# Kernel tuning notes

Hardware: AMD Instinct MI355X
Metric: run time of the kernel (lower is better)

Reference implementation:

```python
"""Bidirectional hybrid encoder trunk: interleaved differential-attention / short-gated-conv layers, each followed by a gated ConvFFN.
Inputs: x (BATCH, SEQ, D_MODEL) float32, positions (BATCH, SEQ) int32, stacked per-layer parameters.
Output: (BATCH, SEQ, D_MODEL) after a final RMSNorm.
"""
import math
import jax, jax.numpy as jnp
from jax import lax


D_MODEL = 1024
BATCH = 32
SEQ = 2048
DEPTH = 2

N_MIXERS = 2
N_HEADS = 8
HEAD_DIM = 64
V_DIM = 2 * HEAD_DIM
Q_BLOCK = 128
ROPE_THETA = 10000.0
CONV_WIDTH = 3
D_FF = 2816
RMS_EPS = 1e-5
N_ATTN_LAYERS = (DEPTH + N_MIXERS - 1) // N_MIXERS
N_CONV_LAYERS = (DEPTH + N_MIXERS - 2) // N_MIXERS


def rms_norm(x, g):
    xf = x.astype(jnp.float32)
    y = xf * lax.rsqrt(jnp.mean(xf * xf, axis=-1, keepdims=True) + RMS_EPS)
    return (y * g.astype(jnp.float32)).astype(x.dtype)


def dwconv3(x, w):
    xp = jnp.pad(x, ((0, 0), (1, 1), (0, 0)))
    return xp[:, :-2] * w[0] + xp[:, 1:-1] * w[1] + xp[:, 2:] * w[2]


def rotary_cos_sin(positions, dim):
    inv_freq = ROPE_THETA ** (-jnp.arange(0, dim, 2, dtype=jnp.float32) / dim)
    ang = positions.astype(jnp.float32)[..., None] * inv_freq
    return jnp.cos(ang), jnp.sin(ang)


def apply_rotary(x, cos, sin):
    x1, x2 = jnp.split(x.astype(jnp.float32), 2, axis=-1)
    c = cos[:, :, None, :]
    s = sin[:, :, None, :]
    return jnp.concatenate([x1 * c - x2 * s, x2 * c + x1 * s], axis=-1).astype(x.dtype)


def diff_attention(h, positions, w_qkv, lq1, lk1, lq2, lk2, subln_g, w_o, lambda_init):
    B, S, _ = h.shape
    q, k, v = jnp.split(h @ w_qkv, 3, axis=-1)
    q = q.reshape(B, S, 2 * N_HEADS, HEAD_DIM)
    k = k.reshape(B, S, 2 * N_HEADS, HEAD_DIM)
    v = v.reshape(B, S, N_HEADS, V_DIM)
    cos, sin = rotary_cos_sin(positions, HEAD_DIM)
    q = apply_rotary(q, cos, sin) * (HEAD_DIM ** -0.5)
    k = apply_rotary(k, cos, sin)
    q = q.reshape(B, S, N_HEADS, 2, HEAD_DIM)
    k = k.reshape(B, S, N_HEADS, 2, HEAD_DIM)
    lq1f, lk1f = lq1.astype(jnp.float32), lk1.astype(jnp.float32)
    lq2f, lk2f = lq2.astype(jnp.float32), lk2.astype(jnp.float32)
    lam = jnp.exp(jnp.sum(lq1f * lk1f)) - jnp.exp(jnp.sum(lq2f * lk2f)) + lambda_init
    nb = S // Q_BLOCK
    qb = q.reshape(B, nb, Q_BLOCK, N_HEADS, 2, HEAD_DIM).transpose(1, 0, 2, 3, 4, 5)

    def attend(q_blk):
        s = jnp.einsum('bqhcd,bkhcd->bhcqk', q_blk, k, preferred_element_type=jnp.float32)
        p = jax.nn.softmax(s, axis=-1)
        a = p[:, :, 0] - lam * p[:, :, 1]
        return jnp.einsum('bhqk,bkhe->bqhe', a.astype(v.dtype), v)

    o = lax.map(attend, qb)
    o = o.transpose(1, 0, 2, 3, 4).reshape(B, S, N_HEADS, V_DIM)
    o = rms_norm(o, subln_g) * (1.0 - lambda_init)
    return o.reshape(B, S, N_HEADS * V_DIM) @ w_o


def short_conv_mixer(h, w_in, conv_w, w_out):
    b, c, u = jnp.split(h @ w_in, 3, axis=-1)
    return (b * dwconv3(c * u, conv_w)) @ w_out


def conv_ffn(h, w_up, conv_w, conv_b, w_down):
    u = dwconv3(h @ w_up, conv_w) + conv_b
    gate, val = jnp.split(u, 2, axis=-1)
    return (jax.nn.silu(gate) * val) @ w_down


def setup_inputs(seed: int = 0) -> dict:
    key = jax.random.key(seed)
    ks = jax.random.split(key, 24)

    def nrm(k, shape, scale):
        return jax.random.normal(k, shape, dtype=jnp.float32) * scale

    NA, NC, L = N_ATTN_LAYERS, N_CONV_LAYERS, DEPTH
    x = nrm(ks[0], (BATCH, SEQ, D_MODEL), 1.0)
    positions = jnp.broadcast_to(jnp.arange(SEQ, dtype=jnp.int32), (BATCH, SEQ))
    return {
        'x': x,
        'positions': positions,
        'attn_norm_g': 1.0 + nrm(ks[1], (NA, D_MODEL), 0.02),
        'attn_w_qkv': nrm(ks[2], (NA, D_MODEL, 3 * D_MODEL), D_MODEL ** -0.5),
        'attn_lambda_q1': nrm(ks[3], (NA, HEAD_DIM), 0.1),
        'attn_lambda_k1': nrm(ks[4], (NA, HEAD_DIM), 0.1),
        'attn_lambda_q2': nrm(ks[5], (NA, HEAD_DIM), 0.1),
        'attn_lambda_k2': nrm(ks[6], (NA, HEAD_DIM), 0.1),
        'attn_subln_g': 1.0 + nrm(ks[7], (NA, V_DIM), 0.02),
        'attn_w_o': nrm(ks[8], (NA, D_MODEL, D_MODEL), D_MODEL ** -0.5),
        'conv_norm_g': 1.0 + nrm(ks[9], (NC, D_MODEL), 0.02),
        'conv_w_in': nrm(ks[10], (NC, D_MODEL, 3 * D_MODEL), D_MODEL ** -0.5),
        'conv_w': nrm(ks[11], (NC, CONV_WIDTH, D_MODEL), CONV_WIDTH ** -0.5),
        'conv_w_out': nrm(ks[12], (NC, D_MODEL, D_MODEL), D_MODEL ** -0.5),
        'ffn_norm_g': 1.0 + nrm(ks[13], (L, D_MODEL), 0.02),
        'ffn_w_up': nrm(ks[14], (L, D_MODEL, 2 * D_FF), D_MODEL ** -0.5),
        'ffn_conv_w': nrm(ks[15], (L, CONV_WIDTH, 2 * D_FF), CONV_WIDTH ** -0.5),
        'ffn_conv_b': nrm(ks[16], (L, 2 * D_FF), 0.02),
        'ffn_w_down': nrm(ks[17], (L, D_FF, D_MODEL), D_FF ** -0.5),
        'final_norm_g': 1.0 + nrm(ks[18], (D_MODEL,), 0.02),
    }


def reference(x, positions, attn_norm_g, attn_w_qkv, attn_lambda_q1, attn_lambda_k1, attn_lambda_q2, attn_lambda_k2, attn_subln_g, attn_w_o, conv_norm_g, conv_w_in, conv_w, conv_w_out, ffn_norm_g, ffn_w_up, ffn_conv_w, ffn_conv_b, ffn_w_down, final_norm_g):
    for i in range(DEPTH):
        if i % N_MIXERS == 0:
            a = i // N_MIXERS
            lambda_init = 0.8 - 0.6 * math.exp(-0.3 * i)
            h = rms_norm(x, attn_norm_g[a])
            x = x + diff_attention(h, positions, attn_w_qkv[a], attn_lambda_q1[a], attn_lambda_k1[a],
                                   attn_lambda_q2[a], attn_lambda_k2[a], attn_subln_g[a], attn_w_o[a],
                                   lambda_init)
        else:
            c = i // N_MIXERS
            h = rms_norm(x, conv_norm_g[c])
            x = x + short_conv_mixer(h, conv_w_in[c], conv_w[c], conv_w_out[c])
        h = rms_norm(x, ffn_norm_g[i])
        x = x + conv_ffn(h, ffn_w_up[i], ffn_conv_w[i], ffn_conv_b[i], ffn_w_down[i])
    return rms_norm(x, final_norm_g)
```

## Files before the change

### kernel.hip

```cpp
#include <hip/hip_runtime.h>
#include <hip/hip_cooperative_groups.h>
#include <cstdio>
#include <cstdint>
namespace pg8 {
#define PG8_LAS __attribute__((address_space(3)))
typedef unsigned short bf16_t;
typedef short bf16x8 __attribute__((ext_vector_type(8)));
typedef float f32x4 __attribute__((ext_vector_type(4)));
typedef unsigned u32x4 __attribute__((ext_vector_type(4)));
constexpr int BM = 256, BK = 64, HALF = 128, HTB = HALF * BK * 2  , STAGE_BYTES = 8 * HTB, NXCD = 8, WGM = 8;

__host__ __device__ __forceinline__ int lds_byte(int r, int c) { const int st = (r >> 4) * 2 + (c >> 5), rr = r & 15, cc = c & 31, ob = rr * 64 + cc * 2; return st * 1024 + (ob ^ (((ob >> 9) & 1) << 5)); }
__host__ __device__ __forceinline__ void stage_rc(int b, int& R, int& C) { const int st = b / 1024, sb = b % 1024, swz = sb ^ (((sb >> 9) & 1) << 5); R = (st >> 1) * 16 + swz / 64; C = (st & 1) * 32 + (swz % 64) / 2; }
__host__ __device__ __forceinline__ int perm32(int rho) { const int n = rho >> 4, i = rho & 15; return 8 * (i >> 2) + 4 * n + (i & 3); }

struct Unit { int pm, pn; };
struct Gemm { const bf16_t* A; const bf16_t* Bt; int M, N, K; };

struct StaticOrder {
    int nM, nN, nwg, G, c;
    __host__ __device__ void init(int M, int N, int G_, int c_) { nM = M / BM; nN = N / BM; nwg = nM * nN; G = G_; c = c_; }
    __host__ __device__ bool next(int i, Unit& u) const {
        const long L = (long)i * G + c; if (L >= nwg) return false;
        int wgid = (int)L; { const int q = nwg / NXCD, r = nwg % NXCD, xcd = wgid % NXCD, off = wgid / NXCD; wgid = (xcd < r ? xcd * (q + 1) : r * (q + 1) + (xcd - r) * q) + off; }
        const int nig = WGM * nN, gid = wgid / nig, fm = gid * WGM, gsz = (nM - fm) < WGM ? (nM - fm) : WGM;
        u.pm = fm + ((wgid % nig) % gsz); u.pn = (wgid % nig) / gsz; return true;
    }
    __device__ __forceinline__ void a_ready(const Unit&) const {}
    __device__ __forceinline__ void done(const Unit&) const {}
};

__device__ __forceinline__ unsigned cvt_pk_bf16(float lo, float hi) { unsigned r; asm volatile("v_cvt_pk_bf16_f32 %0, %1, %2" : "=v"(r) : "v"(lo), "v"(hi)); return r; }
typedef float f32x2 __attribute__((ext_vector_type(2)));

__device__ __forceinline__ float row_rstd(const float* ssq, int row) {
    const f32x4* p = (const f32x4*)(ssq + (size_t)row * 16);
    const f32x4 a = p[0], b = p[1], c = p[2], d = p[3];
    const float s = (((a[0] + a[1]) + (a[2] + a[3])) + ((b[0] + b[1]) + (b[2] + b[3]))) + (((c[0] + c[1]) + (c[2] + c[3])) + ((d[0] + d[1]) + (d[2] + d[3])));
    return __builtin_amdgcn_rsqf(s * (1.0f / 1024.0f) + 1e-5f);
}
struct EpiRope {
    static constexpr bool PERM = true, AFTER_DRAIN = false;
    bf16_t* Q; bf16_t* K; bf16_t* V; const float* ssq; const float* tcos; const float* tsin; float qscale;
    __device__ __forceinline__ void operator()(const f32x4 (&acc)[2][2][4][2], const Unit& u, int wr, int wc, int fr, int fq) const {
        const int t = u.pn >> 2;
        const int colt = (u.pn & 3) * BM + wc * 32 + 8 * fq;
        const int row0 = u.pm * BM + wr * 64 + fr;
        const int fi = 4 * ((wc & 1) * 4 + fq);
        if (t < 2) {
            bf16_t* base = (t == 0) ? Q : K; const float sc = (t == 0) ? qscale : 1.f;
#pragma unroll
            for (int ai = 0; ai < 2; ++ai)
#pragma unroll
                for (int m = 0; m < 4; ++m) {
                    const int row = row0 + ai * HALF + m * 16;
                    const float rs = row_rstd(ssq, row) * sc;
                    bf16_t* rowp = base + (size_t)row * 1024 + colt;
                    const f32x4 c4 = *(const f32x4*)(tcos + (size_t)row * 32 + fi), s4 = *(const f32x4*)(tsin + (size_t)row * 32 + fi);
#pragma unroll
                    for (int bj = 0; bj < 2; ++bj) {
                        const f32x4 x1 = acc[ai][bj][m][0] * rs, x2 = acc[ai][bj][m][1] * rs;
                        const f32x4 y1 = x1 * c4 - x2 * s4, y2 = x2 * c4 + x1 * s4;
                        u32x4 w; w.x = cvt_pk_bf16(y1[0], y1[1]); w.y = cvt_pk_bf16(y1[2], y1[3]); w.z = cvt_pk_bf16(y2[0], y2[1]); w.w = cvt_pk_bf16(y2[2], y2[3]);
                        *(u32x4*)(rowp + bj * HALF) = w;
                    }
                }
        } else {
#pragma unroll
            for (int ai = 0; ai < 2; ++ai)
#pragma unroll
                for (int m = 0; m < 4; ++m) {
                    const int row = row0 + ai * HALF + m * 16;
                    const float rs = row_rstd(ssq, row);
                    bf16_t* rowp = V + (size_t)row * 1024 + colt;
#pragma unroll
                    for (int bj = 0; bj < 2; ++bj) {
                        const f32x4 v0 = acc[ai][bj][m][0] * rs, v1 = acc[ai][bj][m][1] * rs;
                        u32x4 w; w.x = cvt_pk_bf16(v0[0], v0[1]); w.y = cvt_pk_bf16(v0[2], v0[3]); w.z = cvt_pk_bf16(v1[0], v1[1]); w.w = cvt_pk_bf16(v1[2], v1[3]);
                        *(u32x4*)(rowp + bj * HALF) = w;
                    }
                }
        }
    }
};
struct EpiScale {
    static constexpr bool PERM = true, AFTER_DRAIN = false;
    bf16_t* O; int ldc; const float* ssq; int row_off;
    __device__ __forceinline__ void operator()(const f32x4 (&acc)[2][2][4][2], const Unit& u, int wr, int wc, int fr, int fq) const {
        const int row0 = u.pm * BM + wr * 64 + fr, col0 = u.pn * BM + wc * 32 + 8 * fq;
#pragma unroll
        for (int ai = 0; ai < 2; ++ai)
#pragma unroll
            for (int m = 0; m < 4; ++m) {
                const int row = row0 + ai * HALF + m * 16;
                const float rs = row_rstd(ssq, row_off + row);
                bf16_t* rowp = O + (size_t)row * ldc + col0;
#pragma unroll
                for (int bj = 0; bj < 2; ++bj) {
                    const f32x4 v0 = acc[ai][bj][m][0] * rs, v1 = acc[ai][bj][m][1] * rs;
                    u32x4 w; w.x = cvt_pk_bf16(v0[0], v0[1]); w.y = cvt_pk_bf16(v0[2], v0[3]); w.z = cvt_pk_bf16(v1[0], v1[1]); w.w = cvt_pk_bf16(v1[2], v1[3]);
                    *(u32x4*)(rowp + bj * HALF) = w;
                }
            }
    }
};
struct EpiRes {
    static constexpr bool PERM = false, AFTER_DRAIN = false;
    const float* base; float* out; bf16_t* xb; float* ssq_out;
    __device__ __forceinline__ void operator()(const f32x4 (&acc)[2][2][4][2], const Unit& u, int wr, int wc, int fr, int fq) const {
        typedef unsigned u32x2v __attribute__((ext_vector_type(2)));
        const int row0 = u.pm * BM + wr * 64 + fr, col0 = u.pn * BM + wc * 32 + 4 * fq;
#pragma unroll
        for (int ai = 0; ai < 2; ++ai)
#pragma unroll
            for (int m = 0; m < 4; ++m) {
                const int row = row0 + ai * HALF + m * 16; const size_t off = (size_t)row * 1024 + col0; float ss = 0.f;
#pragma unroll
                for (int bj = 0; bj < 2; ++bj)
#pragma unroll
                    for (int n = 0; n < 2; ++n) {
                        const f32x4 bs = *(const f32x4*)(base + off + bj * HALF + n * 16);
                        const f32x4 o = bs + acc[ai][bj][m][n];
                        *(f32x4*)(out + off + bj * HALF + n * 16) = o;
                        ss += (o[0] * o[0] + o[1] * o[1]) + (o[2] * o[2] + o[3] * o[3]);
                        if (xb) { u32x2v w; w.x = cvt_pk_bf16(o[0], o[1]); w.y = cvt_pk_bf16(o[2], o[3]); *(u32x2v*)(xb + off + bj * HALF + n * 16) = w; }
                    }
                ss += __shfl_xor(ss, 16); ss += __shfl_xor(ss, 32);
                if (fq == 0) ssq_out[(size_t)row * 16 + u.pn * 4 + wc] = ss;
            }
    }
};
template <class Epi, class Sched, bool ALIGN_EPI = false, bool SP2 = false>
__device__ __forceinline__ void gemm_phase(PG8_LAS unsigned char* lds, const Gemm g, const Sched& S, const Epi& E) {
    int tid = threadIdx.x; asm volatile("" : "+v"(tid));
    const int wid = __builtin_amdgcn_readfirstlane(tid >> 6), lane = tid & 63, wr = wid >> 2, wc = wid & 3, fr = lane & 15, fq = lane >> 4;
    const int K = g.K, nt = K / BK;
    unsigned voffA[2], voffB[2];
#pragma unroll
    for (int i = 0; i < 2; ++i) { int R, C; stage_rc(tid * 16 + i * 8192, R, C); const int Rb = Epi::PERM ? ((R & ~31) + perm32(R & 31)) : R;
        voffA[i] = (unsigned)(R * K + C) * 2u; voffB[i] = (unsigned)(Rb * K + C) * 2u; }
    const size_t kstep = (size_t)(BK * 2);
    const size_t hstep = (size_t)HALF * K * 2;
    const size_t tstep = 2 * hstep;
    const unsigned ldsw = (unsigned)wid * 1024u;
    const int aoff = lds_byte(wr * 64 + fr, fq * 8), boff = lds_byte(wc * 32 + fr, fq * 8);
#define PG8_SA(b, h) (((b) * 2 + (h)) * HTB)
#define PG8_SB(b, h) ((4 + (b) * 2 + (h)) * HTB)
#define PG8_STAGE(bufoff, gbase, voff) do { _Pragma("unroll") for (int _i = 0; _i < 2; ++_i) \
        __builtin_amdgcn_global_load_lds((const unsigned*)((const char*)(gbase) + (voff)[_i]), (PG8_LAS unsigned*)(lds + (bufoff) + ldsw + _i * 8192), 16, 0, 0); } while (0)
#define PG8_LDA(dst, b, h) do { _Pragma("unroll") for (int m = 0; m < 4; ++m) _Pragma("unroll") for (int k = 0; k < 2; ++k) dst[m][k] = *(const PG8_LAS bf16x8*)(lds + PG8_SA(b, h) + aoff + m * 2048 + k * 1024); } while (0)
#define PG8_LDB(dst, b, h) do { _Pragma("unroll") for (int n = 0; n < 2; ++n) _Pragma("unroll") for (int k = 0; k < 2; ++k) dst[n][k] = *(const PG8_LAS bf16x8*)(lds + PG8_SB(b, h) + boff + n * 2048 + k * 1024); } while (0)
#define PG8_MMA(ai, bj, At, Bt) do { __builtin_amdgcn_s_setprio(1); _Pragma("unroll") for (int m = 0; m < 4; ++m) _Pragma("unroll") for (int n = 0; n < 2; ++n) _Pragma("unroll") for (int k = 0; k < 2; ++k) \
        acc[ai][bj][m][n] = __builtin_amdgcn_mfma_f32_16x16x32_bf16(Bt[n][k], At[m][k], acc[ai][bj][m][n], 0, 0, 0); __builtin_amdgcn_s_setprio(0); } while (0)
#define PG8_WAIT_V(n) asm volatile("s_waitcnt vmcnt(" #n ")" ::: "memory")
#define PG8_WAIT_L(n) asm volatile("s_waitcnt lgkmcnt(" #n ")" ::: "memory")
#define PG8_BAR __builtin_amdgcn_s_barrier()
#define PG8_SCHED __builtin_amdgcn_sched_barrier(0)
    Unit cur, nxt; int ui = 0;
    if (!S.next(0, cur)) return;
    f32x4 acc[2][2][4][2];
#pragma unroll
    for (int a = 0; a < 2; ++a)
#pragma unroll
        for (int b = 0; b < 2; ++b)
#pragma unroll
            for (int m = 0; m < 4; ++m)
#pragma unroll
                for (int n = 0; n < 2; ++n) acc[a][b][m][n] = (f32x4){0.f, 0.f, 0.f, 0.f};
    bf16x8 At[4][2], B0[2][2], B1[2][2];
    const char* cA = (const char*)g.A + (size_t)cur.pm * tstep; const char* cB = (const char*)g.Bt + (size_t)cur.pn * tstep;
    S.a_ready(cur);
    if constexpr (SP2) {
        PG8_STAGE(PG8_SB(0, 0), cB, voffB); PG8_STAGE(PG8_SB(0, 1), cB + hstep, voffB); PG8_STAGE(PG8_SA(0, 0), cA, voffA); PG8_STAGE(PG8_SA(0, 1), cA + hstep, voffA);
        if (wr == 1) PG8_BAR;
        PG8_WAIT_V(2); PG8_BAR;
        PG8_STAGE(PG8_SB(1, 0), cB + kstep, voffB); PG8_STAGE(PG8_SA(1, 0), cA + kstep, voffA); PG8_STAGE(PG8_SB(1, 1), cB + hstep + kstep, voffB);
        PG8_WAIT_V(6); PG8_BAR;
    } else {
        PG8_STAGE(PG8_SB(0, 0), cB, voffB); PG8_STAGE(PG8_SA(0, 0), cA, voffA); PG8_STAGE(PG8_SB(0, 1), cB + hstep, voffB); PG8_STAGE(PG8_SA(0, 1), cA + hstep, voffA);
        if (wr == 1) PG8_BAR;
        PG8_WAIT_V(4); PG8_BAR;
        PG8_STAGE(PG8_SB(1, 0), cB + kstep, voffB); PG8_STAGE(PG8_SA(1, 0), cA + kstep, voffA); PG8_STAGE(PG8_SB(1, 1), cB + hstep + kstep, voffB);
        PG8_WAIT_V(6); PG8_BAR;
    }
    for (;;) {
        const bool has_next = S.next(ui + 1, nxt);
        const char* nA = has_next ? (const char*)g.A + (size_t)nxt.pm * tstep : cA; const char* nB = has_next ? (const char*)g.Bt + (size_t)nxt.pn * tstep : cB;
        for (int t = 0; t < nt; t += 2) {
            const bool last = (t == nt - 2);
            const char* a1 = cA + (size_t)(t + 1) * kstep;
            const char* a2 = last ? nA : cA + (size_t)(t + 2) * kstep; const char* b2 = last ? nB : cB + (size_t)(t + 2) * kstep;
            const char* a3 = a2 + kstep; const char* b3 = b2 + kstep;
            if (last && has_next) S.a_ready(nxt);
            if constexpr (SP2) {
            PG8_LDB(B0, 0, 0); PG8_LDB(B1, 0, 1); PG8_SCHED; PG8_LDA(At, 0, 0); PG8_STAGE(PG8_SA(1, 1), a1 + hstep, voffA);
            PG8_WAIT_V(8); PG8_WAIT_L(0); PG8_BAR; PG8_MMA(0, 0, At, B0); PG8_MMA(0, 1, At, B1); PG8_BAR; PG8_SCHED;
            PG8_LDA(At, 0, 1); PG8_STAGE(PG8_SB(0, 0), b2, voffB); PG8_STAGE(PG8_SB(0, 1), b2 + hstep, voffB); PG8_STAGE(PG8_SA(0, 0), a2, voffA);
            PG8_WAIT_V(8); PG8_WAIT_L(0); PG8_BAR; PG8_MMA(1, 0, At, B0); PG8_MMA(1, 1, At, B1); PG8_BAR; PG8_SCHED;
            PG8_LDB(B0, 1, 0); PG8_LDB(B1, 1, 1); PG8_SCHED; PG8_LDA(At, 1, 0); PG8_STAGE(PG8_SA(0, 1), a2 + hstep, voffA);
            PG8_WAIT_V(8); PG8_WAIT_L(0); PG8_BAR; PG8_MMA(0, 0, At, B0); PG8_MMA(0, 1, At, B1); PG8_BAR; PG8_SCHED;
            PG8_LDA(At, 1, 1); PG8_STAGE(PG8_SB(1, 0), b3, voffB); PG8_STAGE(PG8_SB(1, 1), b3 + hstep, voffB); PG8_STAGE(PG8_SA(1, 0), a3, voffA);
            PG8_WAIT_V(8); PG8_WAIT_L(0); PG8_BAR; PG8_MMA(1, 0, At, B0); PG8_MMA(1, 1, At, B1); PG8_BAR; PG8_SCHED;
            } else {
            PG8_LDB(B0, 0, 0); PG8_SCHED; PG8_LDA(At, 0, 0); PG8_STAGE(PG8_SA(1, 1), a1 + hstep, voffA);
            PG8_WAIT_L(8); PG8_BAR; PG8_WAIT_L(0); PG8_MMA(0, 0, At, B0); PG8_BAR; PG8_SCHED;
            PG8_LDB(B1, 0, 1); PG8_STAGE(PG8_SB(0, 0), b2, voffB);
            PG8_BAR; PG8_WAIT_L(0); PG8_MMA(0, 1, At, B1); PG8_BAR;
            PG8_LDA(At, 0, 1); PG8_STAGE(PG8_SA(0, 0), a2, voffA);
            PG8_BAR; PG8_WAIT_L(0); PG8_MMA(1, 0, At, B0); PG8_BAR; PG8_SCHED;
            PG8_STAGE(PG8_SB(0, 1), b2 + hstep, voffB);
            PG8_WAIT_V(6); PG8_BAR; PG8_MMA(1, 1, At, B1); PG8_BAR;
            PG8_LDB(B0, 1, 0); PG8_SCHED; PG8_LDA(At, 1, 0); PG8_STAGE(PG8_SA(0, 1), a2 + hstep, voffA);
            PG8_WAIT_L(8); PG8_BAR; PG8_WAIT_L(0); PG8_MMA(0, 0, At, B0); PG8_BAR; PG8_SCHED;
            PG8_LDB(B1, 1, 1); PG8_STAGE(PG8_SB(1, 0), b3, voffB);
            PG8_BAR; PG8_WAIT_L(0); PG8_MMA(0, 1, At, B1); PG8_BAR;
            PG8_LDA(At, 1, 1); PG8_STAGE(PG8_SA(1, 0), a3, voffA);
            PG8_BAR; PG8_WAIT_L(0); PG8_MMA(1, 0, At, B0); PG8_BAR; PG8_SCHED;
            PG8_STAGE(PG8_SB(1, 1), b3 + hstep, voffB);
            PG8_WAIT_V(6); PG8_BAR; PG8_MMA(1, 1, At, B1); PG8_BAR;
            }
        }
        if constexpr (ALIGN_EPI) { if (wr == 0) PG8_BAR; }
        if constexpr (!Epi::AFTER_DRAIN) { E(acc, cur, wr, wc, fr, fq); S.done(cur); }
        if (!has_next) break;
#pragma unroll
        for (int a = 0; a < 2; ++a)
#pragma unroll
            for (int b = 0; b < 2; ++b)
#pragma unroll
                for (int m = 0; m < 4; ++m)
#pragma unroll
                    for (int n = 0; n < 2; ++n) acc[a][b][m][n] = (f32x4){0.f, 0.f, 0.f, 0.f};
        cur = nxt; cA = nA; cB = nB; ++ui;
        if constexpr (ALIGN_EPI) { if (wr == 1) PG8_BAR; }
    }
    PG8_WAIT_V(0);
    if constexpr (!ALIGN_EPI) { if (wr == 0) PG8_BAR; }
    PG8_BAR;
    if constexpr (Epi::AFTER_DRAIN) { E.fused(acc, cur, wr, wc, fr, fq, lds, wid, lane); S.done(cur); }
#undef PG8_SA
#undef PG8_SB
#undef PG8_STAGE
#undef PG8_LDA
#undef PG8_LDB
#undef PG8_MMA
#undef PG8_WAIT_V
#undef PG8_WAIT_L
#undef PG8_BAR
#undef PG8_SCHED
}
}

namespace att {
typedef unsigned short bf16_t;
using bf16x8 = __attribute__((ext_vector_type(8))) short;
using s16x4  = __attribute__((ext_vector_type(4))) short;
using f32x16 = __attribute__((ext_vector_type(16))) float;
using u32x4  = __attribute__((ext_vector_type(4))) unsigned;
using f32x4a = __attribute__((ext_vector_type(4))) float;
constexpr int DV = 128, DQK = 64, NW = 8, QBLK = 32, KVBLK = 64, LD = 1024, SEQ = 2048;
constexpr int SHM_V = KVBLK * DV * 2, SHM_K = KVBLK * DQK * 2, OFF_V = 0, OFF_K = 2 * SHM_V, OFF_WS = OFF_K + 2 * SHM_K, SHM_TOTAL = OFF_WS + NW * 64 * 4;
constexpr float THR2 = 11.5f;
#define AKSW(row, colB) ((row) * 128 + ((colB) ^ ((((row) >> 1) & 7) << 4)))
#define ASBAR() __builtin_amdgcn_sched_barrier(0)
__device__ __forceinline__ int crow(int r, int hi) { return (r & 3) + 8 * (r >> 2) + 4 * hi; }
__device__ __forceinline__ unsigned cvtpk(float lo, float hi) { unsigned r; asm volatile("v_cvt_pk_bf16_f32 %0, %1, %2" : "=v"(r) : "v"(lo), "v"(hi)); return r; }

__device__ __forceinline__ void partialSM(f32x16& p0, f32x16& p1, float& m_reg, float& mn, float& alpha) {
  float pmax = p0[0];
#pragma unroll
  for (int r = 1; r < 16; ++r) pmax = fmaxf(pmax, p0[r]);
#pragma unroll
  for (int r = 0; r < 16; ++r) pmax = fmaxf(pmax, p1[r]);
  { auto rr = __builtin_amdgcn_permlane32_swap(__float_as_uint(pmax), __float_as_uint(pmax), false, false);
    pmax = fmaxf(__uint_as_float(rr[0]), __uint_as_float(rr[1])); }
  if (__builtin_expect(__all(pmax - m_reg <= THR2), 1)) { mn = m_reg; alpha = 1.f; }
  else { mn = fmaxf(m_reg, pmax); alpha = __builtin_amdgcn_exp2f(m_reg - mn); m_reg = mn; }
#pragma unroll
  for (int r = 0; r < 16; ++r) p0[r] = p0[r] - mn;
#pragma unroll
  for (int r = 0; r < 16; ++r) p1[r] = p1[r] - mn;
#pragma unroll
// ... 145 lines not shown
        }
      }
    }
  }
}
#undef AKSW
#undef ASBAR
}

namespace cg = cooperative_groups;
#define LAS __attribute__((address_space(3)))
typedef unsigned short bf16;
typedef unsigned v4u __attribute__((ext_vector_type(4)));
typedef float f32x4 __attribute__((ext_vector_type(4)));
typedef short bf16x8 __attribute__((ext_vector_type(8)));
constexpr int NWAVES = 8, NTHR = 512;
constexpr int BATCH = 32, SEQ = 2048, D = 1024, M = BATCH * SEQ, FF = 2816, FF2 = 2 * FF, NH = 8;
constexpr int MH = M / 2;
constexpr size_t MiB = 1u << 20;
constexpr size_t WS_WQKV = 0, WS_WO = 6 * MiB, WS_WIN = 8 * MiB, WS_WOUT = 14 * MiB, WS_WUP0 = 16 * MiB, WS_WUP1 = 27 * MiB, WS_WDN0 = 38 * MiB, WS_WDN1 = 44 * MiB;
constexpr size_t WS_COS = 64 * MiB, WS_SIN = 72 * MiB;
constexpr size_t WS_SSQ = 80 * MiB, SSQ_BYTES = 4 * MiB;
constexpr size_t WS_XB = 104 * MiB;
constexpr size_t WS_R = 232 * MiB;
constexpr size_t WS_Q = WS_R, WS_K = WS_R + 128 * MiB, WS_V = WS_R + 256 * MiB, WS_O = WS_R + 384 * MiB;
constexpr size_t WS_G = WS_R, WS_U = WS_R + 352 * MiB;
constexpr size_t WS_STASH = 936 * MiB;
constexpr size_t WS_END = 1000 * MiB;
constexpr int LDS_BYTES = 147456;
static_assert(att::SHM_TOTAL <= 131072, "attention LDS");

__device__ __forceinline__ unsigned f2bf(float f) { unsigned u = __builtin_bit_cast(unsigned, f); return (u + 0x7fffu + ((u >> 16) & 1u)) >> 16; }
__device__ __forceinline__ unsigned pk2(float lo, float hi) { return f2bf(lo) | (f2bf(hi) << 16); }
__device__ __forceinline__ float bflo(unsigned w) { return __builtin_bit_cast(float, w << 16); }
__device__ __forceinline__ float bfhi(unsigned w) { return __builtin_bit_cast(float, w & 0xffff0000u); }
__device__ __forceinline__ float wave_sum(float v) {
#pragma unroll
    for (int o = 1; o < 64; o <<= 1) v += __shfl_xor(v, o);
    return v;
}
__device__ __forceinline__ int dest_row(int mode, int n) {
    if (mode == 1 && n < 2048) { const int d = n & 63, dd = d & 31; return (n & ~63) + 8 * (dd >> 2) + (dd & 3) + ((d >> 5) << 2); }
    return n;
}
__device__ __forceinline__ void transpose_item(const float* W, int K, int N, bf16* WT, const float* gk, int mode, LAS float* scr, int item, int lane) {
    const int nblk = N / 32, kb = item / nblk, nb = item % nblk, k0 = 64 * kb, n0 = 32 * nb;
#pragma unroll 8
    for (int i = 0; i < 32; ++i) { const int kk = 2 * i + (lane >> 5); const float g = gk ? gk[k0 + kk] : 1.f; scr[kk * 33 + (lane & 31)] = W[(size_t)(k0 + kk) * N + n0 + (lane & 31)] * g; }
    asm volatile("s_waitcnt lgkmcnt(0)" ::: "memory");
    const int c = lane & 7;
#pragma unroll
    for (int j = 0; j < 4; ++j) { const int n = (lane >> 3) + 8 * j; const LAS float* s = scr + (8 * c) * 33 + n;
        v4u o; o.x = pk2(s[0 * 33], s[1 * 33]); o.y = pk2(s[2 * 33], s[3 * 33]); o.z = pk2(s[4 * 33], s[5 * 33]); o.w = pk2(s[6 * 33], s[7 * 33]);
        *(v4u*)(WT + (size_t)dest_row(mode, n0 + n) * K + k0 + 8 * c) = o; }
    asm volatile("s_waitcnt lgkmcnt(0)" ::: "memory");
}
__device__ __forceinline__ void sincos_cw(float a, float& s, float& c) {
    const float kf = rintf(a * 0.63661977236758134f); const int k = (int)kf;
    float r = fmaf(kf, -1.5703125f, a); r = fmaf(kf, -4.837512969970703125e-4f, r); r = fmaf(kf, -7.54978995489188216e-8f, r);
    const float z = r * r;
    const float sp = fmaf(r * z, fmaf(z, fmaf(z, -1.9515295891e-4f, 8.3321608736e-3f), -1.6666654611e-1f), r);
    const float cp = fmaf(z * z, fmaf(z, fmaf(z, 2.443315711809948e-5f, -1.388731625493765e-3f), 4.166664568298827e-2f), fmaf(z, -0.5f, 1.0f));
    const float ss = (k & 1) ? cp : sp, cc = (k & 1) ? sp : cp;
    s = (k & 2) ? -ss : ss; c = ((k + 1) & 2) ? -cc : cc;
}

struct Args {
    const float* x; const int* pos;
    const float *attn_g, *w_qkv, *lq1, *lk1, *lq2, *lk2, *subg, *w_o, *conv_g, *w_in, *conv_w, *w_out, *ffn_g, *w_up, *ffn_cw, *ffn_cb, *w_dn, *fin_g;
    float* out; unsigned char* ws;
};

__device__ __forceinline__ void ffn_ew_phase(const bf16* U, bf16* G, const float* cw, const float* cb, int gtid, int nthreads) {
    constexpr int TC = 32, NFC = FF / 8, NITEM = (MH / TC) * NFC;
    for (int it = gtid; it < NITEM; it += nthreads) {
        const int fc = it % NFC, tc = it / NFC, t0 = tc * TC, f0 = fc * 8;
        float wg[3][8], wv[3][8], bg[8], bv[8];
#pragma unroll
        for (int j = 0; j < 3; ++j)
#pragma unroll
            for (int h = 0; h < 2; ++h) { const f32x4 a = *(const f32x4*)(cw + (size_t)j * FF2 + f0 + 4 * h), b = *(const f32x4*)(cw + (size_t)j * FF2 + FF + f0 + 4 * h);
#pragma unroll
                for (int e = 0; e < 4; ++e) { wg[j][4 * h + e] = a[e]; wv[j][4 * h + e] = b[e]; } }
#pragma unroll
        for (int h = 0; h < 2; ++h) { const f32x4 a = *(const f32x4*)(cb + f0 + 4 * h), b = *(const f32x4*)(cb + FF + f0 + 4 * h);
#pragma unroll
            for (int e = 0; e < 4; ++e) { bg[4 * h + e] = a[e]; bv[4 * h + e] = b[e]; } }
        const bf16* up = U + (size_t)t0 * FF2 + f0;
        const v4u zero = {0u, 0u, 0u, 0u};
        v4u pg, pv, cg_, cv, ng, nv;
        if (t0 % SEQ == 0) { pg = zero; pv = zero; } else { pg = *(const v4u*)(up - FF2); pv = *(const v4u*)(up - FF2 + FF); }
        cg_ = *(const v4u*)(up); cv = *(const v4u*)(up + FF);
#pragma unroll 4
        for (int i = 0; i < TC; ++i) {
            if (i == TC - 1 && (t0 + TC) % SEQ == 0) { ng = zero; nv = zero; } else { ng = *(const v4u*)(up + (size_t)(i + 1) * FF2); nv = *(const v4u*)(up + (size_t)(i + 1) * FF2 + FF); }
            v4u o;
#pragma unroll
            for (int q = 0; q < 4; ++q) {
                const float g0 = fmaf(wg[0][2 * q], bflo(pg[q]), fmaf(wg[1][2 * q], bflo(cg_[q]), fmaf(wg[2][2 * q], bflo(ng[q]), bg[2 * q])));
                const float g1 = fmaf(wg[0][2 * q + 1], bfhi(pg[q]), fmaf(wg[1][2 * q + 1], bfhi(cg_[q]), fmaf(wg[2][2 * q + 1], bfhi(ng[q]), bg[2 * q + 1])));
                const float v0 = fmaf(wv[0][2 * q], bflo(pv[q]), fmaf(wv[1][2 * q], bflo(cv[q]), fmaf(wv[2][2 * q], bflo(nv[q]), bv[2 * q])));
                const float v1 = fmaf(wv[0][2 * q + 1], bfhi(pv[q]), fmaf(wv[1][2 * q + 1], bfhi(cv[q]), fmaf(wv[2][2 * q + 1], bfhi(nv[q]), bv[2 * q + 1])));
                const float s0 = g0 * __builtin_amdgcn_rcpf(1.f + __builtin_amdgcn_exp2f(-1.4426950408889634f * g0));
                const float s1 = g1 * __builtin_amdgcn_rcpf(1.f + __builtin_amdgcn_exp2f(-1.4426950408889634f * g1));
                o[q] = pk2(s0 * v0, s1 * v1);
            }
            *(v4u*)(G + (size_t)(t0 + i) * FF + f0) = o;
            pg = cg_; pv = cv; cg_ = ng; cv = nv;
        }
    }
}
__device__ __forceinline__ void mixer_ew_phase(const bf16* R, bf16* Y, const float* cw, int gtid, int nthreads) {
    constexpr int TC = 32, NFC = D / 8, NITEM = (M / TC) * NFC;
    for (int it = gtid; it < NITEM; it += nthreads) {
        const int fc = it % NFC, tc = it / NFC, t0 = tc * TC, f0 = fc * 8;
        float w[3][8];
#pragma unroll
        for (int j = 0; j < 3; ++j)
#pragma unroll
            for (int h = 0; h < 2; ++h) { const f32x4 a = *(const f32x4*)(cw + (size_t)j * D + f0 + 4 * h);
#pragma unroll
                for (int e = 0; e < 4; ++e) w[j][4 * h + e] = a[e]; }
        const bf16* rp = R + (size_t)t0 * (3 * D) + f0;
        float p[8], c[8], n[8];
#define MIX_CU(dst, ptr) do { const v4u c_ = *(const v4u*)((ptr) + D), u_ = *(const v4u*)((ptr) + 2 * D); \
        _Pragma("unroll") for (int q = 0; q < 4; ++q) { dst[2 * q] = bflo(c_[q]) * bflo(u_[q]); dst[2 * q + 1] = bfhi(c_[q]) * bfhi(u_[q]); } } while (0)
        if (t0 % SEQ == 0) {
#pragma unroll
            for (int e = 0; e < 8; ++e) p[e] = 0.f;
        } else MIX_CU(p, rp - 3 * D);
        MIX_CU(c, rp);
#pragma unroll 4
        for (int i = 0; i < TC; ++i) {
            if (i == TC - 1 && (t0 + TC) % SEQ == 0) {
#pragma unroll
                for (int e = 0; e < 8; ++e) n[e] = 0.f;
            } else MIX_CU(n, rp + (size_t)(i + 1) * (3 * D));
            const v4u b_ = *(const v4u*)(rp + (size_t)i * (3 * D));
            v4u o;
#pragma unroll
            for (int q = 0; q < 4; ++q) {
                const float y0 = bflo(b_[q]) * fmaf(w[0][2 * q], p[2 * q], fmaf(w[1][2 * q], c[2 * q], w[2][2 * q] * n[2 * q]));
                const float y1 = bfhi(b_[q]) * fmaf(w[0][2 * q + 1], p[2 * q + 1], fmaf(w[1][2 * q + 1], c[2 * q + 1], w[2][2 * q + 1] * n[2 * q + 1]));
                o[q] = pk2(y0, y1);
            }
            *(v4u*)(Y + (size_t)(t0 + i) * D + f0) = o;
#pragma unroll
            for (int e = 0; e < 8; ++e) { p[e] = c[e]; c[e] = n[e]; }
        }
#undef MIX_CU
    }
}

typedef const __attribute__((address_space(4))) Args* CArgs;
__device__ __forceinline__ CArgs get_args() { CArgs p = (CArgs)__builtin_amdgcn_kernarg_segment_ptr(); asm volatile("" : "+s"(p)); return p; }
#define WSP(off) (a->ws + (off))
#define WUP_T(l) ((bf16*)WSP(WS_WUP0 + (size_t)(l) * (WS_WUP1 - WS_WUP0)))
#define WDN_T(l) ((bf16*)WSP(WS_WDN0 + (size_t)(l) * (WS_WDN1 - WS_WDN0)))
#define SSQ(i) ((float*)WSP(WS_SSQ + (size_t)(i) * SSQ_BYTES))
#define GEO() int tid = threadIdx.x; asm volatile("" : "+v"(tid)); const int lane = tid & 63, wave = __builtin_amdgcn_readfirstlane(tid >> 6); const int G = gridDim.x, bx = blockIdx.x; \
    const int vcu = (G % 8 == 0) ? (bx % 8) * (G / 8) + bx / 8 : bx; const int gw = vcu * NWAVES + wave, NGW = G * NWAVES, gtid = bx * NTHR + tid, NT = G * NTHR; \
    (void)lane; (void)gw; (void)NGW; (void)gtid; (void)NT; (void)vcu

__global__ void __launch_bounds__(NTHR, 2) mega_fwd(Args a_unused) {
    extern __shared__ __attribute__((aligned(16))) unsigned char lds[];
    cg::grid_group grid = cg::this_grid();
    LAS unsigned char* ldsl = (LAS unsigned char*)lds;

    {
        CArgs a = get_args(); GEO();
        bf16* Wqkv_t = (bf16*)WSP(WS_WQKV); bf16* Wo_t = (bf16*)WSP(WS_WO); bf16* Win_t = (bf16*)WSP(WS_WIN); bf16* Wout_t = (bf16*)WSP(WS_WOUT);
        float* tcos = (float*)WSP(WS_COS); float* tsin = (float*)WSP(WS_SIN); bf16* XB = (bf16*)WSP(WS_XB);
        LAS float* scr = (LAS float*)(ldsl + wave * 16384);
        constexpr int I_QKV = (D / 64) * (3 * D / 32), I_O = (D / 64) * (D / 32), I_UP = (D / 64) * (FF2 / 32), I_DN = (FF / 64) * (D / 32);
        constexpr int NITEMS = 2 * I_QKV + 2 * I_O + 2 * I_UP + 2 * I_DN;
        for (int it = gw; it < NITEMS; it += NGW) {
            int r = it;
            if (r < I_QKV) { transpose_item(a->w_qkv, D, 3 * D, Wqkv_t, a->attn_g, 1, scr, r, lane); continue; } r -= I_QKV;
            if (r < I_QKV) { transpose_item(a->w_in, D, 3 * D, Win_t, a->conv_g, 0, scr, r, lane); continue; } r -= I_QKV;
            if (r < I_O) { transpose_item(a->w_o, D, D, Wo_t, nullptr, 0, scr, r, lane); continue; } r -= I_O;
            if (r < I_O) { transpose_item(a->w_out, D, D, Wout_t, nullptr, 0, scr, r, lane); continue; } r -= I_O;
            if (r < I_UP) { transpose_item(a->w_up, D, FF2, WUP_T(0), a->ffn_g, 0, scr, r, lane); continue; } r -= I_UP;
            if (r < I_UP) { transpose_item(a->w_up + (size_t)D * FF2, D, FF2, WUP_T(1), a->ffn_g + D, 0, scr, r, lane); continue; } r -= I_UP;
            if (r < I_DN) { transpose_item(a->w_dn, FF, D, WDN_T(0), nullptr, 0, scr, r, lane); continue; } r -= I_DN;
            transpose_item(a->w_dn + (size_t)FF * D, FF, D, WDN_T(1), nullptr, 0, scr, r, lane);
        }
        const int* pos = a->pos;
        for (int i = gtid; i < M * 32; i += NT) {
            const int d = i & 31; const float inv = __builtin_amdgcn_exp2f(-(float)d * (13.287712379549449f / 32.0f));
            float s, c; sincos_cw((float)pos[i >> 5] * inv, s, c); tcos[i] = c; tsin[i] = s;
        }
        const float* x = a->x; float* ssq0 = SSQ(0);
        for (int m = gw; m < M; m += NGW) {
            const f32x4* xr = (const f32x4*)(x + (size_t)m * D) + lane; float s = 0.f;
            unsigned long long* o8 = (unsigned long long*)(XB + (size_t)m * D) + lane;
#pragma unroll
            for (int j = 0; j < 4; ++j) { const f32x4 v = xr[64 * j]; s += (v.x * v.x + v.y * v.y) + (v.z * v.z + v.w * v.w);
                o8[64 * j] = (unsigned long long)pk2(v.x, v.y) | ((unsigned long long)pk2(v.z, v.w) << 32); }
            s = wave_sum(s);
            if (lane < 16) ssq0[(size_t)m * 16 + lane] = lane == 0 ? s : 0.f;
        }
    }
    grid.sync();

    {
        CArgs a = get_args();
        pg8::Gemm g{(bf16*)WSP(WS_XB), (bf16*)WSP(WS_WQKV), M, 3 * D, D}; pg8::StaticOrder S; S.init(M, 3 * D, gridDim.x, blockIdx.x);
        pg8::EpiRope E{(bf16*)WSP(WS_Q), (bf16*)WSP(WS_K), (bf16*)WSP(WS_V), SSQ(0), (float*)WSP(WS_COS), (float*)WSP(WS_SIN), 0.125f * 1.4426950408889634f};
        pg8::gemm_phase<pg8::EpiRope, pg8::StaticOrder, true, true>(ldsl, g, S, E);
    }
    grid.sync();
    {
        CArgs a = get_args(); GEO();
        const float lambda_init = 0.8f - 0.6f * 1.0f;
        const float s1 = wave_sum(a->lq1[lane] * a->lk1[lane]), s2 = wave_sum(a->lq2[lane] * a->lk2[lane]);
        const float lam = __expf(s1) - __expf(s2) + lambda_init;
        const bf16* Qb = (const bf16*)WSP(WS_Q); const bf16* Kb = (const bf16*)WSP(WS_K); const bf16* Vb = (const bf16*)WSP(WS_V); bf16* Ob = (bf16*)WSP(WS_O);
        float* stash = (float*)WSP(WS_STASH); const float* subg = a->subg;
#pragma unroll 1
        for (int i = 0;; ++i) {
            const int id = i * G + vcu; if (id >= BATCH * NH * (SEQ / 256)) break;
            const int bh = id >> 3, qb = id & 7;
            att::attn_unit(bh >> 3, bh & 7, qb, Qb, Kb, Vb, Ob, stash, lam, subg, 1.0f - lambda_init, (char*)lds);
        }
    }
    grid.sync();
    {
        CArgs a = get_args();
        pg8::Gemm g{(bf16*)WSP(WS_O), (bf16*)WSP(WS_WO), M, D, D}; pg8::StaticOrder S; S.init(M, D, gridDim.x, blockIdx.x);
        pg8::EpiRes E{a->x, a->out, (bf16*)WSP(WS_XB), SSQ(1)};
        pg8::gemm_phase<pg8::EpiRes, pg8::StaticOrder, true, true>(ldsl, g, S, E);
    }
    grid.sync();
#pragma unroll 1
    for (int layer = 0; layer < 2; ++layer) {
        if (layer == 1) {
            {   CArgs a = get_args();
                pg8::Gemm g{(bf16*)WSP(WS_XB), (bf16*)WSP(WS_WIN), M, 3 * D, D}; pg8::StaticOrder S; S.init(M, 3 * D, gridDim.x, blockIdx.x);
                pg8::EpiScale E{(bf16*)WSP(WS_Q), 3 * D, SSQ(2), 0};
                pg8::gemm_phase<pg8::EpiScale, pg8::StaticOrder, true, true>(ldsl, g, S, E); }
            grid.sync();
            {   CArgs a = get_args(); GEO();
                mixer_ew_phase((const bf16*)WSP(WS_Q), (bf16*)WSP(WS_O), a->conv_w, gtid, NT); }
            grid.sync();
            {   CArgs a = get_args();
                pg8::Gemm g{(bf16*)WSP(WS_O), (bf16*)WSP(WS_WOUT), M, D, D}; pg8::StaticOrder S; S.init(M, D, gridDim.x, blockIdx.x);
                pg8::EpiRes E{a->out, a->out, (bf16*)WSP(WS_XB), SSQ(3)};
                pg8::gemm_phase<pg8::EpiRes, pg8::StaticOrder, true, true>(ldsl, g, S, E); }
            grid.sync();
        }
#pragma unroll 1
        for (int hf = 0; hf < 2; ++hf) {
            {   CArgs a = get_args();
                pg8::Gemm g{(bf16*)WSP(WS_XB) + (size_t)hf * MH * D, WUP_T(layer), MH, FF2, D}; pg8::StaticOrder S; S.init(MH, FF2, gridDim.x, blockIdx.x);
                pg8::EpiScale E{(bf16*)WSP(WS_U), FF2, SSQ(layer == 0 ? 1 : 3), hf * MH};
                pg8::gemm_phase<pg8::EpiScale, pg8::StaticOrder, true, true>(ldsl, g, S, E); }
            grid.sync();
            {   CArgs a = get_args(); GEO();
                ffn_ew_phase((const bf16*)WSP(WS_U), (bf16*)WSP(WS_G) + (size_t)hf * MH * FF, a->ffn_cw + (size_t)layer * 3 * FF2, a->ffn_cb + (size_t)layer * FF2, gtid, NT); }
            grid.sync();
        }
        {   CArgs a = get_args();
            pg8::Gemm g{(bf16*)WSP(WS_G), WDN_T(layer), M, D, FF}; pg8::StaticOrder S; S.init(M, D, gridDim.x, blockIdx.x);
            pg8::EpiRes E{a->out, a->out, layer == 0 ? (bf16*)WSP(WS_XB) : (bf16*)nullptr, SSQ(layer == 0 ? 2 : 4)};
            pg8::gemm_phase<pg8::EpiRes, pg8::StaticOrder, true, true>(ldsl, g, S, E); }
        grid.sync();
    }
    {   CArgs a = get_args(); GEO();
        float* out = a->out; const float* fg = a->fin_g; const float* ssq4 = SSQ(4);
        for (int m = gw; m < M; m += NGW) {
            const float rs = pg8::row_rstd(ssq4, m);
            f32x4* xr = (f32x4*)(out + (size_t)m * D) + lane; const f32x4* gr = (const f32x4*)fg + lane;
#pragma unroll
            for (int j = 0; j < 4; ++j) { const f32x4 v = xr[64 * j], g = gr[64 * j]; xr[64 * j] = v * rs * g; }
        }
    }
}

extern "C" void kernel_launch(void* const* d_in, const int* in_sizes, int n_in, void* d_out, int out_size, void* d_ws, size_t ws_size, hipStream_t stream) {
    static int grid = 0;
    if (grid == 0) {
        if (n_in != 20 || in_sizes[0] != M * D || out_size != M * D || ws_size < WS_END) { fprintf(stderr, "kernel_launch: shape mismatch n_in %d in0 %d out %d ws %zu\n", n_in, n_in > 0 ? in_sizes[0] : -1, out_size, ws_size); grid = -1; return; }
        int dev = 0, cus = 0, per_cu = 0;
        if (hipGetDevice(&dev) != hipSuccess || hipDeviceGetAttribute(&cus, hipDeviceAttributeMultiprocessorCount, dev) != hipSuccess) { grid = -1; return; }
        if (hipFuncSetAttribute((const void*)mega_fwd, hipFuncAttributeMaxDynamicSharedMemorySize, LDS_BYTES) != hipSuccess) { fprintf(stderr, "kernel_launch: hipFuncSetAttribute failed\n"); grid = -1; return; }
        if (hipOccupancyMaxActiveBlocksPerMultiprocessor(&per_cu, (const void*)mega_fwd, NTHR, LDS_BYTES) != hipSuccess || per_cu < 1) { fprintf(stderr, "kernel_launch: occupancy query says %d\n", per_cu); per_cu = 1; }
        (void)hipGetLastError();
        grid = cus;
    }
    if (grid < 0) return;
    Args a{};
    a.x = (const float*)d_in[0]; a.pos = (const int*)d_in[1];
    a.attn_g = (const float*)d_in[2]; a.w_qkv = (const float*)d_in[3]; a.lq1 = (const float*)d_in[4]; a.lk1 = (const float*)d_in[5]; a.lq2 = (const float*)d_in[6]; a.lk2 = (const float*)d_in[7];
    a.subg = (const float*)d_in[8]; a.w_o = (const float*)d_in[9]; a.conv_g = (const float*)d_in[10]; a.w_in = (const float*)d_in[11]; a.conv_w = (const float*)d_in[12]; a.w_out = (const float*)d_in[13];
    a.ffn_g = (const float*)d_in[14]; a.w_up = (const float*)d_in[15]; a.ffn_cw = (const float*)d_in[16]; a.ffn_cb = (const float*)d_in[17]; a.w_dn = (const float*)d_in[18]; a.fin_g = (const float*)d_in[19];
    a.out = (float*)d_out; a.ws = (unsigned char*)d_ws;
    void* args[] = {&a};
    const hipError_t e = hipLaunchCooperativeKernel((const void*)mega_fwd, dim3(grid), dim3(NTHR), args, LDS_BYTES, stream);
    if (e != hipSuccess) fprintf(stderr, "kernel_launch: cooperative launch failed: %s (grid %d)\n", hipGetErrorString(e), grid);
}
```

Before: 6.133 ms.

## Keep residual stream in bf16 and batch per-row rstd loads in epilogues

Residual-add epilogues no longer read and write the fp32 residual stream. After the first layer they read the previous residual from the bf16 copy and write only bf16, and the final RMSNorm reads that bf16 buffer. This halves residual-stream traffic in each residual GEMM epilogue, at the cost of bf16 rounding the residual between layers. The rstd computation is also restructured: each lane loads one quarter of the sum-of-squares partials for all eight rows, reduces them with shuffles, and prefetches cos/sin ahead of use. Probe macros (repeat counts, a null epilogue) are added but default to a single normal pass.

Measured after the change: 5.713 ms. 6.9% less time.

```diff
diff --git a/kernel.hip b/kernel.hip
--- a/kernel.hip
+++ b/kernel.hip
@@ -39,6 +39,18 @@
     const float s = (((a[0] + a[1]) + (a[2] + a[3])) + ((b[0] + b[1]) + (b[2] + b[3]))) + (((c[0] + c[1]) + (c[2] + c[3])) + ((d[0] + d[1]) + (d[2] + d[3])));
     return __builtin_amdgcn_rsqf(s * (1.0f / 1024.0f) + 1e-5f);
 }
+__device__ __forceinline__ void rows_rstd(const float* ssq, int row0, int fq, float (&rs)[2][4]) {
+    f32x4 p[2][4];
+#pragma unroll
+    for (int ai = 0; ai < 2; ++ai)
+#pragma unroll
+        for (int m = 0; m < 4; ++m) p[ai][m] = *(const f32x4*)(ssq + (size_t)(row0 + ai * HALF + m * 16) * 16 + 4 * fq);
+#pragma unroll
+    for (int ai = 0; ai < 2; ++ai)
+#pragma unroll
+        for (int m = 0; m < 4; ++m) { float s = (p[ai][m][0] + p[ai][m][1]) + (p[ai][m][2] + p[ai][m][3]); s += __shfl_xor(s, 16); s += __shfl_xor(s, 32);
+            rs[ai][m] = __builtin_amdgcn_rsqf(s * (1.0f / 1024.0f) + 1e-5f); }
+}
 struct EpiRope {
     static constexpr bool PERM = true, AFTER_DRAIN = false;
     bf16_t* Q; bf16_t* K; bf16_t* V; const float* ssq; const float* tcos; const float* tsin; float qscale;
@@ -47,35 +59,39 @@
         const int colt = (u.pn & 3) * BM + wc * 32 + 8 * fq;
         const int row0 = u.pm * BM + wr * 64 + fr;
         const int fi = 4 * ((wc & 1) * 4 + fq);
+        float rs[2][4]; rows_rstd(ssq, row0, fq, rs);
         if (t < 2) {
             bf16_t* base = (t == 0) ? Q : K; const float sc = (t == 0) ? qscale : 1.f;
 #pragma unroll
-            for (int ai = 0; ai < 2; ++ai)
+            for (int ai = 0; ai < 2; ++ai) {
+                f32x4 c4[4], s4[4];
+#pragma unroll
+                for (int m = 0; m < 4; ++m) { const int row = row0 + ai * HALF + m * 16; c4[m] = *(const f32x4*)(tcos + (size_t)row * 32 + fi); s4[m] = *(const f32x4*)(tsin + (size_t)row * 32 + fi); }
 #pragma unroll
                 for (int m = 0; m < 4; ++m) {
                     const int row = row0 + ai * HALF + m * 16;
-                    const float rs = row_rstd(ssq, row) * sc;
+                    const float k = rs[ai][m] * sc;
                     bf16_t* rowp = base + (size_t)row * 1024 + colt;
-                    const f32x4 c4 = *(const f32x4*)(tcos + (size_t)row * 32 + fi), s4 = *(const f32x4*)(tsin + (size_t)row * 32 + fi);
 #pragma unroll
                     for (int bj = 0; bj < 2; ++bj) {
-                        const f32x4 x1 = acc[ai][bj][m][0] * rs, x2 = acc[ai][bj][m][1] * rs;
-                        const f32x4 y1 = x1 * c4 - x2 * s4, y2 = x2 * c4 + x1 * s4;
+                        const f32x4 x1 = acc[ai][bj][m][0] * k, x2 = acc[ai][bj][m][1] * k;
+                        const f32x4 y1 = x1 * c4[m] - x2 * s4[m], y2 = x2 * c4[m] + x1 * s4[m];
                         u32x4 w; w.x = cvt_pk_bf16(y1[0], y1[1]); w.y = cvt_pk_bf16(y1[2], y1[3]); w.z = cvt_pk_bf16(y2[0], y2[1]); w.w = cvt_pk_bf16(y2[2], y2[3]);
                         *(u32x4*)(rowp + bj * HALF) = w;
                     }
                 }
+            }
         } else {
 #pragma unroll
             for (int ai = 0; ai < 2; ++ai)
 #pragma unroll
                 for (int m = 0; m < 4; ++m) {
                     const int row = row0 + ai * HALF + m * 16;
-                    const float rs = row_rstd(ssq, row);
+                    const float k = rs[ai][m];
                     bf16_t* rowp = V + (size_t)row * 1024 + colt;
 #pragma unroll
                     for (int bj = 0; bj < 2; ++bj) {
-                        const f32x4 v0 = acc[ai][bj][m][0] * rs, v1 = acc[ai][bj][m][1] * rs;
+                        const f32x4 v0 = acc[ai][bj][m][0] * k, v1 = acc[ai][bj][m][1] * k;
                         u32x4 w; w.x = cvt_pk_bf16(v0[0], v0[1]); w.y = cvt_pk_bf16(v0[2], v0[3]); w.z = cvt_pk_bf16(v1[0], v1[1]); w.w = cvt_pk_bf16(v1[2], v1[3]);
                         *(u32x4*)(rowp + bj * HALF) = w;
                     }
@@ -88,46 +104,72 @@
     bf16_t* O; int ldc; const float* ssq; int row_off;
     __device__ __forceinline__ void operator()(const f32x4 (&acc)[2][2][4][2], const Unit& u, int wr, int wc, int fr, int fq) const {
         const int row0 = u.pm * BM + wr * 64 + fr, col0 = u.pn * BM + wc * 32 + 8 * fq;
+        float rs[2][4]; rows_rstd(ssq, row_off + row0, fq, rs);
 #pragma unroll
         for (int ai = 0; ai < 2; ++ai)
 #pragma unroll
             for (int m = 0; m < 4; ++m) {
                 const int row = row0 + ai * HALF + m * 16;
-                const float rs = row_rstd(ssq, row_off + row);
+                const float k = rs[ai][m];
                 bf16_t* rowp = O + (size_t)row * ldc + col0;
 #pragma unroll
                 for (int bj = 0; bj < 2; ++bj) {
-                    const f32x4 v0 = acc[ai][bj][m][0] * rs, v1 = acc[ai][bj][m][1] * rs;
+                    const f32x4 v0 = acc[ai][bj][m][0] * k, v1 = acc[ai][bj][m][1] * k;
                     u32x4 w; w.x = cvt_pk_bf16(v0[0], v0[1]); w.y = cvt_pk_bf16(v0[2], v0[3]); w.z = cvt_pk_bf16(v1[0], v1[1]); w.w = cvt_pk_bf16(v1[2], v1[3]);
                     *(u32x4*)(rowp + bj * HALF) = w;
                 }
             }
     }
 };
-struct EpiRes {
-    static constexpr bool PERM = false, AFTER_DRAIN = false;
-    const float* base; float* out; bf16_t* xb; float* ssq_out;
+template <bool BASE_F32> struct EpiRes {
+    static constexpr bool PERM = true, AFTER_DRAIN = false;
+    const float* basef; bf16_t* xb; float* ssq_out;
     __device__ __forceinline__ void operator()(const f32x4 (&acc)[2][2][4][2], const Unit& u, int wr, int wc, int fr, int fq) const {
-        typedef unsigned u32x2v __attribute__((ext_vector_type(2)));
-        const int row0 = u.pm * BM + wr * 64 + fr, col0 = u.pn * BM + wc * 32 + 4 * fq;
-#pragma unroll
-        for (int ai = 0; ai < 2; ++ai)
+        const int row0 = u.pm * BM + wr * 64 + fr, col0 = u.pn * BM + wc * 32 + 8 * fq;
+#pragma unroll
+        for (int ai = 0; ai < 2; ++ai) {
+            f32x4 bf[BASE_F32 ? 4 : 1][2][2]; u32x4 bb[BASE_F32 ? 1 : 4][2];
+#pragma unroll
+            for (int m = 0; m < 4; ++m) { const size_t off = (size_t)(row0 + ai * HALF + m * 16) * 1024 + col0;
+#pragma unroll
+                for (int bj = 0; bj < 2; ++bj) {
+                    if constexpr (BASE_F32) { bf[m][bj][0] = *(const f32x4*)(basef + off + bj * HALF); bf[m][bj][1] = *(const f32x4*)(basef + off + bj * HALF + 4); }
+                    else bb[m][bj] = *(const u32x4*)(xb + off + bj * HALF); } }
 #pragma unroll
             for (int m = 0; m < 4; ++m) {
                 const int row = row0 + ai * HALF + m * 16; const size_t off = (size_t)row * 1024 + col0; float ss = 0.f;
 #pragma unroll
-                for (int bj = 0; bj < 2; ++bj)
-#pragma unroll
-                    for (int n = 0; n < 2; ++n) {
-                        const f32x4 bs = *(const f32x4*)(base + off + bj * HALF + n * 16);
-                        const f32x4 o = bs + acc[ai][bj][m][n];
-                        *(f32x4*)(out + off + bj * HALF + n * 16) = o;
-                        ss += (o[0] * o[0] + o[1] * o[1]) + (o[2] * o[2] + o[3] * o[3]);
-                        if (xb) { u32x2v w; w.x = cvt_pk_bf16(o[0], o[1]); w.y = cvt_pk_bf16(o[2], o[3]); *(u32x2v*)(xb + off + bj * HALF + n * 16) = w; }
-                    }
+                for (int bj = 0; bj < 2; ++bj) {
+                    f32x4 b0, b1;
+                    if constexpr (BASE_F32) { b0 = bf[m][bj][0]; b1 = bf[m][bj][1]; }
+                    else { const u32x4 w = bb[m][bj];
+                        b0 = (f32x4){__builtin_bit_cast(float, w.x << 16), __builtin_bit_cast(float, w.x & 0xffff0000u), __builtin_bit_cast(float, w.y << 16), __builtin_bit_cast(float, w.y & 0xffff0000u)};
+                        b1 = (f32x4){__builtin_bit_cast(float, w.z << 16), __builtin_bit_cast(float, w.z & 0xffff0000u), __builtin_bit_cast(float, w.w << 16), __builtin_bit_cast(float, w.w & 0xffff0000u)}; }
+                    const f32x4 o0 = b0 + acc[ai][bj][m][0], o1 = b1 + acc[ai][bj][m][1];
+                    ss += ((o0[0] * o0[0] + o0[1] * o0[1]) + (o0[2] * o0[2] + o0[3] * o0[3])) + ((o1[0] * o1[0] + o1[1] * o1[1]) + (o1[2] * o1[2] + o1[3] * o1[3]));
+                    u32x4 w; w.x = cvt_pk_bf16(o0[0], o0[1]); w.y = cvt_pk_bf16(o0[2], o0[3]); w.z = cvt_pk_bf16(o1[0], o1[1]); w.w = cvt_pk_bf16(o1[2], o1[3]);
+                    *(u32x4*)(xb + off + bj * HALF) = w;
+                }
                 ss += __shfl_xor(ss, 16); ss += __shfl_xor(ss, 32);
                 if (fq == 0) ssq_out[(size_t)row * 16 + u.pn * 4 + wc] = ss;
             }
+        }
+    }
+};
+struct EpiNull {
+    static constexpr bool PERM = true, AFTER_DRAIN = false;
+    float* sink;
+    __device__ __forceinline__ void operator()(const f32x4 (&acc)[2][2][4][2], const Unit& u, int wr, int wc, int fr, int fq) const {
+        float s = 0.f;
+#pragma unroll
+        for (int ai = 0; ai < 2; ++ai)
+#pragma unroll
+            for (int bj = 0; bj < 2; ++bj)
+#pragma unroll
+                for (int m = 0; m < 4; ++m)
+#pragma unroll
+                    for (int n = 0; n < 2; ++n) s += (acc[ai][bj][m][n][0] + acc[ai][bj][m][n][1]) + (acc[ai][bj][m][n][2] + acc[ai][bj][m][n][3]);
+        if (s == 1.2345678e30f) sink[0] = s;
     }
 };
 template <class Epi, class Sched, bool ALIGN_EPI = false, bool SP2 = false>
@@ -579,6 +621,15 @@
     }
 }
 
+#ifndef PROBE_ATTN
+#define PROBE_ATTN 1
+#endif
+#ifndef PROBE_EW
+#define PROBE_EW 1
+#endif
+#ifndef PROBE_QKV
+#define PROBE_QKV 1
+#endif
 typedef const __attribute__((address_space(4))) Args* CArgs;
 __device__ __forceinline__ CArgs get_args() { CArgs p = (CArgs)__builtin_amdgcn_kernarg_segment_ptr(); asm volatile("" : "+s"(p)); return p; }
 #define WSP(off) (a->ws + (off))
@@ -634,7 +685,10 @@
         CArgs a = get_args();
         pg8::Gemm g{(bf16*)WSP(WS_XB), (bf16*)WSP(WS_WQKV), M, 3 * D, D}; pg8::StaticOrder S; S.init(M, 3 * D, gridDim.x, blockIdx.x);
         pg8::EpiRope E{(bf16*)WSP(WS_Q), (bf16*)WSP(WS_K), (bf16*)WSP(WS_V), SSQ(0), (float*)WSP(WS_COS), (float*)WSP(WS_SIN), 0.125f * 1.4426950408889634f};
-        pg8::gemm_phase<pg8::EpiRope, pg8::StaticOrder, true, true>(ldsl, g, S, E);
+        for (int rep = 0; rep < PROBE_QKV; ++rep) pg8::gemm_phase<pg8::EpiRope, pg8::StaticOrder, true, true>(ldsl, g, S, E);
+#ifdef PROBE_KLOOP
+        { pg8::EpiNull EN{(float*)WSP(WS_STASH)}; pg8::gemm_phase<pg8::EpiNull, pg8::StaticOrder, true, true>(ldsl, g, S, EN); }
+#endif
     }
     grid.sync();
     {
@@ -645,6 +699,8 @@
         const bf16* Qb = (const bf16*)WSP(WS_Q); const bf16* Kb = (const bf16*)WSP(WS_K); const bf16* Vb = (const bf16*)WSP(WS_V); bf16* Ob = (bf16*)WSP(WS_O);
         float* stash = (float*)WSP(WS_STASH); const float* subg = a->subg;
 #pragma unroll 1
+        for (int rep = 0; rep < PROBE_ATTN; ++rep)
+#pragma unroll 1
         for (int i = 0;; ++i) {
             const int id = i * G + vcu; if (id >= BATCH * NH * (SEQ / 256)) break;
             const int bh = id >> 3, qb = id & 7;
@@ -655,8 +711,8 @@
     {
         CArgs a = get_args();
         pg8::Gemm g{(bf16*)WSP(WS_O), (bf16*)WSP(WS_WO), M, D, D}; pg8::StaticOrder S; S.init(M, D, gridDim.x, blockIdx.x);
-        pg8::EpiRes E{a->x, a->out, (bf16*)WSP(WS_XB), SSQ(1)};
-        pg8::gemm_phase<pg8::EpiRes, pg8::StaticOrder, true, true>(ldsl, g, S, E);
+        pg8::EpiRes<true> E{a->x, (bf16*)WSP(WS_XB), SSQ(1)};
+        pg8::gemm_phase<pg8::EpiRes<true>, pg8::StaticOrder, true, true>(ldsl, g, S, E);
     }
     grid.sync();
 #pragma unroll 1
@@ -672,8 +728,8 @@
             grid.sync();
             {   CArgs a = get_args();
                 pg8::Gemm g{(bf16*)WSP(WS_O), (bf16*)WSP(WS_WOUT), M, D, D}; pg8::StaticOrder S; S.init(M, D, gridDim.x, blockIdx.x);
-                pg8::EpiRes E{a->out, a->out, (bf16*)WSP(WS_XB), SSQ(3)};
-                pg8::gemm_phase<pg8::EpiRes, pg8::StaticOrder, true, true>(ldsl, g, S, E); }
+                pg8::EpiRes<false> E{nullptr, (bf16*)WSP(WS_XB), SSQ(3)};
+                pg8::gemm_phase<pg8::EpiRes<false>, pg8::StaticOrder, true, true>(ldsl, g, S, E); }
             grid.sync();
         }
 #pragma unroll 1
@@ -684,22 +740,23 @@
                 pg8::gemm_phase<pg8::EpiScale, pg8::StaticOrder, true, true>(ldsl, g, S, E); }
             grid.sync();
             {   CArgs a = get_args(); GEO();
-                ffn_ew_phase((const bf16*)WSP(WS_U), (bf16*)WSP(WS_G) + (size_t)hf * MH * FF, a->ffn_cw + (size_t)layer * 3 * FF2, a->ffn_cb + (size_t)layer * FF2, gtid, NT); }
+                for (int rep = 0; rep < PROBE_EW; ++rep) ffn_ew_phase((const bf16*)WSP(WS_U), (bf16*)WSP(WS_G) + (size_t)hf * MH * FF, a->ffn_cw + (size_t)layer * 3 * FF2, a->ffn_cb + (size_t)layer * FF2, gtid, NT); }
             grid.sync();
         }
         {   CArgs a = get_args();
             pg8::Gemm g{(bf16*)WSP(WS_G), WDN_T(layer), M, D, FF}; pg8::StaticOrder S; S.init(M, D, gridDim.x, blockIdx.x);
-            pg8::EpiRes E{a->out, a->out, layer == 0 ? (bf16*)WSP(WS_XB) : (bf16*)nullptr, SSQ(layer == 0 ? 2 : 4)};
-            pg8::gemm_phase<pg8::EpiRes, pg8::StaticOrder, true, true>(ldsl, g, S, E); }
+            pg8::EpiRes<false> E{nullptr, (bf16*)WSP(WS_XB), SSQ(layer == 0 ? 2 : 4)};
+            pg8::gemm_phase<pg8::EpiRes<false>, pg8::StaticOrder, true, true>(ldsl, g, S, E); }
         grid.sync();
     }
     {   CArgs a = get_args(); GEO();
-        float* out = a->out; const float* fg = a->fin_g; const float* ssq4 = SSQ(4);
+        float* out = a->out; const float* fg = a->fin_g; const float* ssq4 = SSQ(4); const bf16* XB = (const bf16*)WSP(WS_XB);
         for (int m = gw; m < M; m += NGW) {
             const float rs = pg8::row_rstd(ssq4, m);
-            f32x4* xr = (f32x4*)(out + (size_t)m * D) + lane; const f32x4* gr = (const f32x4*)fg + lane;
-#pragma unroll
-            for (int j = 0; j < 4; ++j) { const f32x4 v = xr[64 * j], g = gr[64 * j]; xr[64 * j] = v * rs * g; }
+            const v4u* xr = (const v4u*)(XB + (size_t)m * D) + lane; f32x4* orow = (f32x4*)(out + (size_t)m * D) + 2 * lane; const f32x4* gr = (const f32x4*)fg + 2 * lane;
+#pragma unroll
+            for (int j = 0; j < 2; ++j) { const v4u w = xr[64 * j]; const f32x4 g0 = gr[128 * j], g1 = gr[128 * j + 1];
+                orow[128 * j] = (f32x4){bflo(w.x), bfhi(w.x), bflo(w.y), bfhi(w.y)} * rs * g0; orow[128 * j + 1] = (f32x4){bflo(w.z), bfhi(w.z), bflo(w.w), bfhi(w.w)} * rs * g1; }
         }
     }
 }
```
